# Performance work log

Hardware: AMD Instinct MI355X
Metric: run time of the kernel (lower is better)

The kernel has to match this reference:

```python
import jax, jax.numpy as jnp
from jax import lax

D_MODEL = 1024
BATCH = 8
SEQ = 4096
DEPTH = 4

GRID_W = 64
CTX_LEN = 256
HEAD_DIM = 64
MIX_WIDTH = D_MODEL
CONV_WIDTH_A = D_MODEL // 4
RWKV_WIDTH = 3 * D_MODEL // 8
LRU_WIDTH = MIX_WIDTH - CONV_WIDTH_A - RWKV_WIDTH
RWKV_HEADS = RWKV_WIDTH // HEAD_DIM
LRU_BLOCKS = LRU_WIDTH // HEAD_DIM
W_LORA = 64
A_LORA = 64
G_LORA = 128
RWKV_COLS = 3 * RWKV_WIDTH + W_LORA + A_LORA + G_LORA
IN_COLS = 3 * CONV_WIDTH_A + RWKV_COLS + 2 * LRU_WIDTH
D_FF = 2816
LRU_C = 8.0
LRU_CONV = 4
NORM_EPS = 1e-6
GN_EPS = 64e-5


def rmsnorm(x, g):
    xf = x.astype(jnp.float32)
    y = xf * lax.rsqrt(jnp.mean(xf * xf, axis=-1, keepdims=True) + NORM_EPS)
    return (y * g.astype(jnp.float32)).astype(x.dtype)


def adaln(cvec, w, b):
    return jnp.split(jax.nn.silu(cvec) @ w + b, 9, axis=-1)


def modulate(h, shift, scale):
    return h * (1.0 + scale) + shift


def macaron_ffn(s, m, g, w_gu, w_down):
    h = modulate(rmsnorm(s, g), m[0], m[1])
    gate, up = jnp.split(h @ w_gu, 2, axis=-1)
    return s + 0.5 * m[2] * ((jax.nn.silu(gate) * up) @ w_down)


def shift_seq(u, o):
    if o == 0:
        return u
    t_len = u.shape[-2]
    pad = [(0, 0)] * u.ndim
    if o > 0:
        pad[-2] = (0, o)
        return jnp.pad(u, pad)[..., o:o + t_len, :]
    pad[-2] = (-o, 0)
    return jnp.pad(u, pad)[..., :t_len, :]


def dwconv(u, w, offsets):
    out = w[0] * shift_seq(u, offsets[0])
    for j in range(1, len(offsets)):
        out = out + w[j] * shift_seq(u, offsets[j])
    return out


def to_col_major(t, rows):
    b, s, ch = t.shape
    return t.reshape(b, rows, GRID_W, ch).transpose(0, 2, 1, 3).reshape(b, s, ch)


def from_col_major(t, rows):
    b, s, ch = t.shape
    return t.reshape(b, GRID_W, rows, ch).transpose(0, 2, 1, 3).reshape(b, s, ch)


def short_conv_mixer(p, conv_w, line_len):
    bg, cg, xin = jnp.split(p, 3, axis=-1)
    u = cg * xin
    b, t_len, ch = u.shape
    u = u.reshape(b, t_len // line_len, line_len, ch)
    y = dwconv(u, conv_w, (-1, 0, 1)).reshape(b, t_len, ch)
    return bg * y


def rwkv_scan(s0, r, w, k, v, kk, a, reverse):
    def step(s, inp):
        r_t, w_t, k_t, v_t, kk_t, a_t = inp
        sa = jnp.einsum('bhvk,bhk->bhv', s, -kk_t)
        s = (s * w_t[:, :, None, :] + sa[..., None] * (kk_t * a_t)[:, :, None, :]
             + v_t[..., None] * k_t[:, :, None, :])
        return s, jnp.einsum('bhvk,bhk->bhv', s, r_t)
    xs = tuple(jnp.moveaxis(t, 1, 0) for t in (r, w, k, v, kk, a))
    s_fin, y = lax.scan(step, s0, xs, reverse=reverse)
    return s_fin, jnp.moveaxis(y, 0, 1)


def rwkv_mixer(p, mu, w0, w2, a0, a2, g2, k_k, k_a, r_k, lnx_g, lnx_b, init):
    dt = p.dtype
    bsz, t_len, _ = p.shape
    R = RWKV_WIDTH
    p = p + mu[0] * (shift_seq(p, -1) - p) + mu[1] * (shift_seq(p, 1) - p)
    r, k, v, dw, da, dg = jnp.split(p, [R, 2 * R, 3 * R, 3 * R + W_LORA, 3 * R + W_LORA + A_LORA], axis=-1)

    def heads(t):
        return t.astype(jnp.float32).reshape(bsz, t_len, RWKV_HEADS, HEAD_DIM)

    g = jax.nn.sigmoid(dg) @ g2
    kk = heads(k * k_k)
    kk = kk * lax.rsqrt(jnp.sum(kk * kk, axis=-1, keepdims=True) + 1e-12)
    rh, vh = heads(r), heads(v)
    rk = r_k.astype(jnp.float32).reshape(RWKV_HEADS, HEAD_DIM)
    tw = jnp.tanh(dw)
    ys, bonuses, finals = [], [], []
    for d in range(2):
        w_log = -jax.nn.softplus(-(w0[d] + tw @ w2[d]).astype(jnp.float32)) - 0.5
        decay = jnp.exp(-jnp.exp(w_log))
        a = jax.nn.sigmoid(a0[d] + da @ a2[d])
        kd = heads(k * (1.0 + (a - 1.0) * k_a))
        s_fin, y = rwkv_scan(init[d], rh, heads(decay), kd, vh, kk, heads(a), reverse=(d == 1))
        ys.append(y)
        bonuses.append(jnp.sum(rh * kd * rk, axis=-1, keepdims=True) * vh)
        finals.append(s_fin)
    y_sum = ys[0] + ys[1]
    mean = jnp.mean(y_sum, axis=-1, keepdims=True)
    var = jnp.mean(jnp.square(y_sum - mean), axis=-1, keepdims=True)
    gn = ((y_sum - mean) * lax.rsqrt(var + GN_EPS)).reshape(bsz, t_len, R) * lnx_g + lnx_b
    out = (gn + (bonuses[0] + bonuses[1]).reshape(bsz, t_len, R)) * g
    return out.astype(dt), (finals[0], finals[1])


def block_diag(u, w):
    b, t_len, _ = u.shape
    ub = u.reshape(b, t_len, LRU_BLOCKS, HEAD_DIM)
    return jnp.einsum('btni,nij->btnj', ub, w).reshape(b, t_len, LRU_WIDTH)


def _lru_combine(e1, e2):
    a1, b1 = e1
    a2, b2 = e2
    return a1 * a2, a2 * b1 + b2


def rglru_mixer(p, conv_w, conv_b, w_r, b_r, w_i, b_i, lam, init):
    dt = p.dtype
    xr, gr = jnp.split(p, 2, axis=-1)
    hs, finals = [], []
    for d, offs in enumerate(((-3, -2, -1, 0), (0, 1, 2, 3))):
        u = dwconv(xr, conv_w[d], offs) + conv_b[d]
        rg = jax.nn.sigmoid(block_diag(u, w_r[d]) + b_r[d])
        ig = jax.nn.sigmoid(block_diag(u, w_i[d]) + b_i[d])
        log_a = -LRU_C * (jax.nn.softplus(-lam[d]) * rg).astype(jnp.float32)
        a = jnp.exp(log_a)
        bterm = jnp.sqrt(-jnp.expm1(2.0 * log_a)) * (ig * u).astype(jnp.float32)
        a_cum, h = lax.associative_scan(_lru_combine, (a, bterm), reverse=(d == 1), axis=1)
        h = h + a_cum * init[d][:, None, :]
        hs.append(h)
        finals.append(h[:, -1] if d == 0 else h[:, 0])
    out = jax.nn.gelu(gr) * (hs[0] + hs[1]).astype(dt)
    return out, (finals[0], finals[1])


def token_mixers(p, line_len, conv_a, rwkv_params, lru_params, rwkv_init, lru_init):
    pa, pb, pc = jnp.split(p, [3 * CONV_WIDTH_A, 3 * CONV_WIDTH_A + RWKV_COLS], axis=-1)
    ya = short_conv_mixer(pa, conv_a, line_len)
    yb, rwkv_fin = rwkv_mixer(pb, *rwkv_params, rwkv_init)
    yc, lru_fin = rglru_mixer(pc, *lru_params, lru_init)
    return jnp.concatenate([ya, yb, yc], axis=-1), rwkv_fin, lru_fin


def setup_inputs(seed: int = 0) -> dict:
    key = jax.random.key(seed)
    ks = iter(jax.random.split(key, 48))
    L, D, R, LW = DEPTH, D_MODEL, RWKV_WIDTH, LRU_WIDTH

    def nrm(shape, scale):
        return jax.random.normal(next(ks), shape, jnp.float32) * scale

    def uni(shape, lo, hi):
        return jax.random.uniform(next(ks), shape, jnp.float32, lo, hi)

    lam_a = uni((L, 2, LW), 0.9, 0.999)
    return {
        'x': nrm((BATCH, SEQ, D), 1.0),
        'c': nrm((BATCH, D), 1.0),
        'ctx': nrm((BATCH, CTX_LEN, D), 1.0),
        'c_ctx': nrm((D,), 1.0),
        'w_mod': nrm((L, D, 9 * D), 0.5 * D ** -0.5),
        'b_mod': nrm((L, 9 * D), 0.01),
        'g_ffn1': 1.0 + nrm((L, D), 0.05),
        'w_gu1': nrm((L, D, 2 * D_FF), D ** -0.5),
        'w_down1': nrm((L, D_FF, D), D_FF ** -0.5),
        'g_mix': 1.0 + nrm((L, D), 0.05),
        'w_in': nrm((L, D, IN_COLS), D ** -0.5),
        'conv_a': nrm((L, 3, CONV_WIDTH_A), 3 ** -0.5),
        'rwkv_mu': uni((L, 2, RWKV_COLS), 0.0, 0.5),
        'rwkv_w0': uni((L, 2, R), -4.0, 1.0),
        'rwkv_w2': nrm((L, 2, W_LORA, R), 0.5 * W_LORA ** -0.5),
        'rwkv_a0': nrm((L, 2, R), 0.5),
        'rwkv_a2': nrm((L, 2, A_LORA, R), 0.5 * A_LORA ** -0.5),
        'rwkv_g2': nrm((L, G_LORA, R), G_LORA ** -0.5),
        'rwkv_kk': 0.85 + nrm((L, R), 0.05),
        'rwkv_ka': 1.0 + nrm((L, R), 0.05),
        'rwkv_rk': nrm((L, R), 0.1),
        'rwkv_lnx_g': 1.0 + nrm((L, R), 0.05),
        'rwkv_lnx_b': nrm((L, R), 0.01),
        'lru_conv_w': nrm((L, 2, LRU_CONV, LW), LRU_CONV ** -0.5),
        'lru_conv_b': nrm((L, 2, LW), 0.01),
        'lru_w_r': nrm((L, 2, LRU_BLOCKS, HEAD_DIM, HEAD_DIM), HEAD_DIM ** -0.5),
        'lru_b_r': nrm((L, 2, LW), 0.01),
        'lru_w_i': nrm((L, 2, LRU_BLOCKS, HEAD_DIM, HEAD_DIM), HEAD_DIM ** -0.5),
        'lru_b_i': nrm((L, 2, LW), 0.01),
        'lru_lam': jnp.log(lam_a) - jnp.log1p(-lam_a),
        'w_out': nrm((L, MIX_WIDTH, D), MIX_WIDTH ** -0.5),
        'g_ffn2': 1.0 + nrm((L, D), 0.05),
        'w_gu2': nrm((L, D, 2 * D_FF), D ** -0.5),
        'w_down2': nrm((L, D_FF, D), D_FF ** -0.5),
        'g_final': 1.0 + nrm((D,), 0.05),
    }


def reference(x, c, ctx, c_ctx, w_mod, b_mod, g_ffn1, w_gu1, w_down1, g_mix, w_in, conv_a,
              rwkv_mu, rwkv_w0, rwkv_w2, rwkv_a0, rwkv_a2, rwkv_g2, rwkv_kk, rwkv_ka, rwkv_rk,
              rwkv_lnx_g, rwkv_lnx_b, lru_conv_w, lru_conv_b, lru_w_r, lru_b_r, lru_w_i, lru_b_i,
              lru_lam, w_out, g_ffn2, w_gu2, w_down2, g_final):
    bsz = x.shape[0]
    rows = x.shape[1] // GRID_W
    s_ctx = ctx
    for l in range(DEPTH):
        last = l == DEPTH - 1
        m_lat = [t[:, None, :] for t in adaln(c, w_mod[l], b_mod[l])]
        m_ctx = adaln(c_ctx, w_mod[l], b_mod[l])
        x = macaron_ffn(x, m_lat[0:3], g_ffn1[l], w_gu1[l], w_down1[l])
        s_ctx = macaron_ffn(s_ctx, m_ctx[0:3], g_ffn1[l], w_gu1[l], w_down1[l])
        p_ctx = modulate(rmsnorm(s_ctx, g_mix[l]), m_ctx[3], m_ctx[4]) @ w_in[l]
        p_lat = modulate(rmsnorm(x, g_mix[l]), m_lat[3], m_lat[4]) @ w_in[l]
        col_major = l % 2 == 1
        if col_major:
            p_lat = to_col_major(p_lat, rows)
        line_len = rows if col_major else GRID_W
        rwkv_p = (rwkv_mu[l], rwkv_w0[l], rwkv_w2[l], rwkv_a0[l], rwkv_a2[l], rwkv_g2[l],
                  rwkv_kk[l], rwkv_ka[l], rwkv_rk[l], rwkv_lnx_g[l], rwkv_lnx_b[l])
        lru_p = (lru_conv_w[l], lru_conv_b[l], lru_w_r[l], lru_b_r[l], lru_w_i[l], lru_b_i[l], lru_lam[l])
        rwkv_zero = jnp.zeros((bsz, RWKV_HEADS, HEAD_DIM, HEAD_DIM), jnp.float32)
        lru_zero = jnp.zeros((bsz, LRU_WIDTH), jnp.float32)
        y_ctx, rwkv_fin, lru_fin = token_mixers(p_ctx, s_ctx.shape[1], conv_a[l], rwkv_p, lru_p,
                                                (rwkv_zero, rwkv_zero), (lru_zero, lru_zero))
        y_lat, _, _ = token_mixers(p_lat, line_len, conv_a[l], rwkv_p, lru_p, rwkv_fin, lru_fin)
        if col_major:
            y_lat = from_col_major(y_lat, rows)
        x = x + m_lat[5] * (y_lat @ w_out[l])
        x = macaron_ffn(x, m_lat[6:9], g_ffn2[l], w_gu2[l], w_down2[l])
        if not last:
            s_ctx = s_ctx + m_ctx[5] * (y_ctx @ w_out[l])
            s_ctx = macaron_ffn(s_ctx, m_ctx[6:9], g_ffn2[l], w_gu2[l], w_down2[l])
    return rmsnorm(x, g_final)
```

## Files before the change

kernel.hip:

```cpp
#include <hip/hip_runtime.h>
#include <hip/hip_cooperative_groups.h>
#include <cstdio>
#include <cstdint>
namespace cg = cooperative_groups;
namespace pg8 {
#define PG8_LAS __attribute__((address_space(3)))
typedef unsigned short bf16_t;
typedef short bf16x8 __attribute__((ext_vector_type(8)));
typedef float f32x4 __attribute__((ext_vector_type(4)));
typedef unsigned u32x4 __attribute__((ext_vector_type(4)));
constexpr int BM = 256, BK = 64, HALF = 128, HTB = HALF * BK * 2  , STAGE_BYTES = 8 * HTB, NXCD = 8, WGM = 8;

__host__ __device__ __forceinline__ int lds_byte(int r, int c) { const int st = (r >> 4) * 2 + (c >> 5), rr = r & 15, cc = c & 31, ob = rr * 64 + cc * 2; return st * 1024 + (ob ^ (((ob >> 9) & 1) << 5)); }
__host__ __device__ __forceinline__ void stage_rc(int b, int& R, int& C) { const int st = b / 1024, sb = b % 1024, swz = sb ^ (((sb >> 9) & 1) << 5); R = (st >> 1) * 16 + swz / 64; C = (st & 1) * 32 + (swz % 64) / 2; }
__host__ __device__ __forceinline__ int perm32(int rho) { const int n = rho >> 4, i = rho & 15; return 8 * (i >> 2) + 4 * n + (i & 3); }

struct Unit { int pm, pn; };
struct Gemm { const bf16_t* A; const bf16_t* Bt; int M, N, K; };

struct StaticOrder {
    int nM, nN, nwg, G, c;
    __host__ __device__ void init(int M, int N, int G_, int c_) { nM = M / BM; nN = N / BM; nwg = nM * nN; G = G_; c = c_; }
    __host__ __device__ bool next(int i, Unit& u) const {
        const long L = (long)i * G + c; if (L >= nwg) return false;
        int wgid = (int)L; { const int q = nwg / NXCD, r = nwg % NXCD, xcd = wgid % NXCD, off = wgid / NXCD; wgid = (xcd < r ? xcd * (q + 1) : r * (q + 1) + (xcd - r) * q) + off; }
        const int nig = WGM * nN, gid = wgid / nig, fm = gid * WGM, gsz = (nM - fm) < WGM ? (nM - fm) : WGM;
        u.pm = fm + ((wgid % nig) % gsz); u.pn = (wgid % nig) / gsz; return true;
    }
    __device__ __forceinline__ void a_ready(const Unit&) const {}
    __device__ __forceinline__ void done(const Unit&) const {}
};

template <class Epi, class Sched, bool ALIGN_EPI = false, bool SP2 = false>
__device__ __forceinline__ void gemm_phase(PG8_LAS unsigned char* lds, const Gemm g, const Sched& S, const Epi& E, const int tid) {
    const int wid = __builtin_amdgcn_readfirstlane(tid >> 6), lane = tid & 63, wr = wid >> 2, wc = wid & 3, fr = lane & 15, fq = lane >> 4;
    const int K = g.K, nt = K / BK;
    unsigned voffA[2], voffB[2];
#pragma unroll
    for (int i = 0; i < 2; ++i) { int R, C; stage_rc(tid * 16 + i * 8192, R, C); const int Rb = Epi::PERM ? ((R & ~31) + perm32(R & 31)) : R;
        voffA[i] = (unsigned)(R * K + C) * 2u; voffB[i] = (unsigned)(Rb * K + C) * 2u; }
    const size_t kstep = (size_t)(BK * 2);
    const size_t hstep = (size_t)HALF * K * 2;
    const size_t tstep = 2 * hstep;
    const unsigned ldsw = (unsigned)wid * 1024u;
    const int aoff = lds_byte(wr * 64 + fr, fq * 8), boff = lds_byte(wc * 32 + fr, fq * 8);
#define PG8_SA(b, h) (((b) * 2 + (h)) * HTB)
#define PG8_SB(b, h) ((4 + (b) * 2 + (h)) * HTB)
#define PG8_STAGE(bufoff, gbase, voff) do { _Pragma("unroll") for (int _i = 0; _i < 2; ++_i) \
        __builtin_amdgcn_global_load_lds((const unsigned*)((const char*)(gbase) + (voff)[_i]), (PG8_LAS unsigned*)(lds + (bufoff) + ldsw + _i * 8192), 16, 0, 0); } while (0)
#define PG8_LDA(dst, b, h) do { _Pragma("unroll") for (int m = 0; m < 4; ++m) _Pragma("unroll") for (int k = 0; k < 2; ++k) dst[m][k] = *(const PG8_LAS bf16x8*)(lds + PG8_SA(b, h) + aoff + m * 2048 + k * 1024); } while (0)
#define PG8_LDB(dst, b, h) do { _Pragma("unroll") for (int n = 0; n < 2; ++n) _Pragma("unroll") for (int k = 0; k < 2; ++k) dst[n][k] = *(const PG8_LAS bf16x8*)(lds + PG8_SB(b, h) + boff + n * 2048 + k * 1024); } while (0)
#define PG8_MMA(ai, bj, At, Bt) do { __builtin_amdgcn_s_setprio(1); _Pragma("unroll") for (int m = 0; m < 4; ++m) _Pragma("unroll") for (int n = 0; n < 2; ++n) _Pragma("unroll") for (int k = 0; k < 2; ++k) \
        acc[ai][bj][m][n] = __builtin_amdgcn_mfma_f32_16x16x32_bf16(Bt[n][k], At[m][k], acc[ai][bj][m][n], 0, 0, 0); __builtin_amdgcn_s_setprio(0); } while (0)
#define PG8_WAIT_V(n) asm volatile("s_waitcnt vmcnt(" #n ")" ::: "memory")
#define PG8_WAIT_L(n) asm volatile("s_waitcnt lgkmcnt(" #n ")" ::: "memory")
#define PG8_BAR __builtin_amdgcn_s_barrier()
#define PG8_SCHED __builtin_amdgcn_sched_barrier(0)
    Unit cur, nxt; int ui = 0;
    if (!S.next(0, cur)) return;
    f32x4 acc[2][2][4][2];
#pragma unroll
    for (int a = 0; a < 2; ++a)
#pragma unroll
        for (int b = 0; b < 2; ++b)
#pragma unroll
            for (int m = 0; m < 4; ++m)
#pragma unroll
                for (int n = 0; n < 2; ++n) acc[a][b][m][n] = (f32x4){0.f, 0.f, 0.f, 0.f};
    bf16x8 At[4][2], B0[2][2], B1[2][2];
    const char* cA = (const char*)g.A + (size_t)cur.pm * tstep; const char* cB = (const char*)g.Bt + (size_t)cur.pn * tstep;
    S.a_ready(cur);
    if constexpr (SP2) {
        PG8_STAGE(PG8_SB(0, 0), cB, voffB); PG8_STAGE(PG8_SB(0, 1), cB + hstep, voffB); PG8_STAGE(PG8_SA(0, 0), cA, voffA); PG8_STAGE(PG8_SA(0, 1), cA + hstep, voffA);
        if (wr == 1) PG8_BAR;
        PG8_WAIT_V(2); PG8_BAR;
        PG8_STAGE(PG8_SB(1, 0), cB + kstep, voffB); PG8_STAGE(PG8_SA(1, 0), cA + kstep, voffA); PG8_STAGE(PG8_SB(1, 1), cB + hstep + kstep, voffB);
        PG8_WAIT_V(6); PG8_BAR;
    } else {
        PG8_STAGE(PG8_SB(0, 0), cB, voffB); PG8_STAGE(PG8_SA(0, 0), cA, voffA); PG8_STAGE(PG8_SB(0, 1), cB + hstep, voffB); PG8_STAGE(PG8_SA(0, 1), cA + hstep, voffA);
        if (wr == 1) PG8_BAR;
        PG8_WAIT_V(4); PG8_BAR;
        PG8_STAGE(PG8_SB(1, 0), cB + kstep, voffB); PG8_STAGE(PG8_SA(1, 0), cA + kstep, voffA); PG8_STAGE(PG8_SB(1, 1), cB + hstep + kstep, voffB);
        PG8_WAIT_V(6); PG8_BAR;
    }
    for (;;) {
        const bool has_next = S.next(ui + 1, nxt);
        const char* nA = has_next ? (const char*)g.A + (size_t)nxt.pm * tstep : cA; const char* nB = has_next ? (const char*)g.Bt + (size_t)nxt.pn * tstep : cB;
        for (int t = 0; t < nt; t += 2) {
            const bool last = (t == nt - 2);
            const char* a1 = cA + (size_t)(t + 1) * kstep;
            const char* a2 = last ? nA : cA + (size_t)(t + 2) * kstep; const char* b2 = last ? nB : cB + (size_t)(t + 2) * kstep;
            const char* a3 = a2 + kstep; const char* b3 = b2 + kstep;
            if (last && has_next) S.a_ready(nxt);
            if constexpr (SP2) {
            PG8_LDB(B0, 0, 0); PG8_LDB(B1, 0, 1); PG8_SCHED; PG8_LDA(At, 0, 0); PG8_STAGE(PG8_SA(1, 1), a1 + hstep, voffA);
            PG8_WAIT_V(8); PG8_WAIT_L(0); PG8_BAR; PG8_MMA(0, 0, At, B0); PG8_MMA(0, 1, At, B1); PG8_BAR; PG8_SCHED;
            PG8_LDA(At, 0, 1); PG8_STAGE(PG8_SB(0, 0), b2, voffB); PG8_STAGE(PG8_SB(0, 1), b2 + hstep, voffB); PG8_STAGE(PG8_SA(0, 0), a2, voffA);
            PG8_WAIT_V(8); PG8_WAIT_L(0); PG8_BAR; PG8_MMA(1, 0, At, B0); PG8_MMA(1, 1, At, B1); PG8_BAR; PG8_SCHED;
            PG8_LDB(B0, 1, 0); PG8_LDB(B1, 1, 1); PG8_SCHED; PG8_LDA(At, 1, 0); PG8_STAGE(PG8_SA(0, 1), a2 + hstep, voffA);
            PG8_WAIT_V(8); PG8_WAIT_L(0); PG8_BAR; PG8_MMA(0, 0, At, B0); PG8_MMA(0, 1, At, B1); PG8_BAR; PG8_SCHED;
            PG8_LDA(At, 1, 1); PG8_STAGE(PG8_SB(1, 0), b3, voffB); PG8_STAGE(PG8_SB(1, 1), b3 + hstep, voffB); PG8_STAGE(PG8_SA(1, 0), a3, voffA);
            PG8_WAIT_V(8); PG8_WAIT_L(0); PG8_BAR; PG8_MMA(1, 0, At, B0); PG8_MMA(1, 1, At, B1); PG8_BAR; PG8_SCHED;
            } else {
            PG8_LDB(B0, 0, 0); PG8_SCHED; PG8_LDA(At, 0, 0); PG8_STAGE(PG8_SA(1, 1), a1 + hstep, voffA);
            PG8_WAIT_L(8); PG8_BAR; PG8_WAIT_L(0); PG8_MMA(0, 0, At, B0); PG8_BAR; PG8_SCHED;
            PG8_LDB(B1, 0, 1); PG8_STAGE(PG8_SB(0, 0), b2, voffB);
            PG8_BAR; PG8_WAIT_L(0); PG8_MMA(0, 1, At, B1); PG8_BAR;
            PG8_LDA(At, 0, 1); PG8_STAGE(PG8_SA(0, 0), a2, voffA);
            PG8_BAR; PG8_WAIT_L(0); PG8_MMA(1, 0, At, B0); PG8_BAR; PG8_SCHED;
            PG8_STAGE(PG8_SB(0, 1), b2 + hstep, voffB);
// ... 235 lines not shown
struct WS {
    float* mods; float* xrctx; bf16* wt; bf16* wt2; bf16* H; bf16* P; bf16* ACT;
    bf16 *scb, *sc_r, *sc_v, *sc_kk, *dgs;
};
__device__ __forceinline__ WS make_ws(unsigned char* ws) {
    WS w; w.mods = (float*)(ws + WS_MODS); w.xrctx = (float*)(ws + WS_XRCTX); w.wt = (bf16*)(ws + WS_WT); w.wt2 = (bf16*)(ws + WS_WT2); w.H = (bf16*)(ws + WS_H); w.P = (bf16*)(ws + WS_A); w.ACT = (bf16*)(ws + WS_A);
    bf16* b = (bf16*)(ws + WS_B);
    w.scb = b; w.sc_r = b; w.sc_v = b + SC_ELEMS; w.sc_kk = b + 2 * SC_ELEMS; w.dgs = b + 9 * SC_ELEMS;
    return w;
}

__device__ __forceinline__ void mods_phase(const int bx, const int G, CArgsP A, const WS& W, LAS unsigned char* lds, int tid, int lane, int wave) {
    LAS float* sl = (LAS float*)lds;
    LAS float* part = sl + 9 * 1024;
    const float* c = A->in[I_C]; const float* cctx = A->in[I_CCTX];
    for (int i = tid; i < 9216; i += NTHR) { const int r = i >> 10, k = i & 1023; const float v = r < 8 ? c[r * 1024 + k] : cctx[k]; sl[i] = siluf_(v); }
    __syncthreads();
    for (int item = bx; item < 288; item += G) {
        const int l = item / 72, cgp = item % 72;
        const float* Wp = A->in[I_WMOD] + (size_t)l * 1024 * 9216 + cgp * 128 + lane * 2;
        float acc[9][2];
#pragma unroll
        for (int r = 0; r < 9; ++r) { acc[r][0] = 0.f; acc[r][1] = 0.f; }
#pragma unroll 8
        for (int kk = 0; kk < 128; ++kk) {
            const int k = wave * 128 + kk;
            const f32x2 w = *(const f32x2*)(Wp + (size_t)k * 9216);
#pragma unroll
            for (int r = 0; r < 9; ++r) { const float s = sl[r * 1024 + k]; acc[r][0] += s * w.x; acc[r][1] += s * w.y; }
        }
#pragma unroll
        for (int r = 0; r < 9; ++r) { part[(wave * 9 + r) * 128 + lane * 2] = acc[r][0]; part[(wave * 9 + r) * 128 + lane * 2 + 1] = acc[r][1]; }
        __syncthreads();
        for (int o = tid; o < 1152; o += NTHR) {
            const int r = o >> 7, cc = o & 127; float s = A->in[I_BMOD][l * 9216 + cgp * 128 + cc];
#pragma unroll
            for (int w8 = 0; w8 < 8; ++w8) s += part[(w8 * 9 + r) * 128 + cc];
            W.mods[(size_t)(l * 9 + r) * 9216 + cgp * 128 + cc] = s;
        }
        __syncthreads();
    }
}

__device__ __forceinline__ void transpose_item(const float* Wsrc, int K, int N, bf16* WT, int kb, int n0, int drow0, LAS float* scr, int lane) {
    const int k0 = 64 * kb;
    float tv[32];
#pragma unroll
    for (int i = 0; i < 32; ++i) tv[i] = Wsrc[(size_t)(k0 + 2 * i + (lane >> 5)) * N + n0 + (lane & 31)];
#pragma unroll
    for (int i = 0; i < 32; ++i) scr[(2 * i + (lane >> 5)) * 33 + (lane & 31)] = tv[i];
    asm volatile("s_waitcnt lgkmcnt(0)" ::: "memory");
    const int c = lane & 7;
#pragma unroll
    for (int j = 0; j < 4; ++j) { const int n = (lane >> 3) + 8 * j; const LAS float* s = scr + (8 * c) * 33 + n;
        v4u o; o.x = pk2(s[0 * 33], s[1 * 33]); o.y = pk2(s[2 * 33], s[3 * 33]); o.z = pk2(s[4 * 33], s[5 * 33]); o.w = pk2(s[6 * 33], s[7 * 33]);
        *(v4u*)(WT + (size_t)(drow0 + n) * K + k0 + 8 * c) = o; }
    asm volatile("s_waitcnt lgkmcnt(0)" ::: "memory");
}
__device__ __forceinline__ int gu_drow(int n0) { return n0 < DFF ? 256 * (n0 >> 7) + (n0 & 127) : 256 * ((n0 - DFF) >> 7) + 128 + ((n0 - DFF) & 127); }
__device__ __forceinline__ void convert_phase(const int bx, const int G, CArgsP A, bf16* wtd, int l, LAS unsigned char* lds, int lane, int wave) {
    LAS float* scr = (LAS float*)(lds + wave * 16384);
    const int gw = bx * NWAVES + wave, NGW = G * NWAVES;
    constexpr int I_GU = (D / 64) * (2 * DFF / 32), I_DN = (DFF / 64) * (D / 32), I_IN = (D / 64) * (INC / 32), I_OUT = (D / 64) * (D / 32);
    constexpr int NITEMS = 2 * I_GU + 2 * I_DN + I_IN + I_OUT;
    for (int it = gw; it < NITEMS; it += NGW) {
        int r = it;
        if (r < I_GU) { const int nblk = 2 * DFF / 32, kb = r / nblk, n0 = (r % nblk) * 32; transpose_item(A->in[I_WGU1] + (size_t)l * D * 2 * DFF, D, 2 * DFF, wtd + WT_GU1, kb, n0, gu_drow(n0), scr, lane); continue; } r -= I_GU;
        if (r < I_GU) { const int nblk = 2 * DFF / 32, kb = r / nblk, n0 = (r % nblk) * 32; transpose_item(A->in[I_WGU2] + (size_t)l * D * 2 * DFF, D, 2 * DFF, wtd + WT_GU2, kb, n0, gu_drow(n0), scr, lane); continue; } r -= I_GU;
        if (r < I_DN) { const int nblk = D / 32, kb = r / nblk, n0 = (r % nblk) * 32; transpose_item(A->in[I_WDOWN1] + (size_t)l * DFF * D, DFF, D, wtd + WT_DOWN1, kb, n0, n0, scr, lane); continue; } r -= I_DN;
        if (r < I_DN) { const int nblk = D / 32, kb = r / nblk, n0 = (r % nblk) * 32; transpose_item(A->in[I_WDOWN2] + (size_t)l * DFF * D, DFF, D, wtd + WT_DOWN2, kb, n0, n0, scr, lane); continue; } r -= I_DN;
        if (r < I_IN) { const int nblk = INC / 32, kb = r / nblk, n0 = (r % nblk) * 32; transpose_item(A->in[I_WIN] + (size_t)l * D * INC, D, INC, wtd + WT_IN, kb, n0, n0, scr, lane); continue; } r -= I_IN;
        { const int nblk = D / 32, kb = r / nblk, n0 = (r % nblk) * 32; transpose_item(A->in[I_WOUT] + (size_t)l * D * D, D, D, wtd + WT_OUT, kb, n0, n0, scr, lane); }
    }
    for (int idx = (bx * NWAVES + wave) * 64 + lane; idx < LORA_N * LORA_K; idx += G * NTHR) {
        const int n = idx % LORA_N, k = idx / LORA_N, kind = n / 384, c = n - kind * 384;
        float v = 0.f;
        if (kind < 2) { if (k < 64) v = A->in[I_W2][((size_t)(l * 2 + kind) * 64 + k) * RW + c]; }
        else if (kind < 4) { if (k >= 64 && k < 128) v = A->in[I_A2][((size_t)(l * 2 + kind - 2) * 64 + (k - 64)) * RW + c]; }
        else if (kind == 4) { if (k >= 128) v = A->in[I_G2][((size_t)l * 128 + (k - 128)) * RW + c]; }
        wtd[WT_LORA + (size_t)n * LORA_K + k] = (bf16)f2bf(v);
    }
}

__device__ __forceinline__ void norm_phase(const int bx, const int G, const float* lat, const float* ctxp, const float* g, const float* mods_l, int ishift, int iscale, bf16* H, int nrows, int lane, int wave) {
    const int gw = bx * NWAVES + wave, NGW = G * NWAVES;
    for (int r0 = gw; r0 < nrows; r0 += 2 * NGW) {
        const int r1 = r0 + NGW < nrows ? r0 + NGW : r0;
        const float* xa = r0 < MLAT ? lat + (size_t)r0 * D : ctxp + (size_t)(r0 - MLAT) * D;
        const float* xb = r1 < MLAT ? lat + (size_t)r1 * D : ctxp + (size_t)(r1 - MLAT) * D;
        f32x4 va[4], vb[4]; float sa = 0.f, sb = 0.f;
#pragma unroll
        for (int j = 0; j < 4; ++j) { va[j] = *(const f32x4*)(xa + (lane + 64 * j) * 4); vb[j] = *(const f32x4*)(xb + (lane + 64 * j) * 4); }
#pragma unroll
        for (int j = 0; j < 4; ++j) { sa += (va[j].x * va[j].x + va[j].y * va[j].y) + (va[j].z * va[j].z + va[j].w * va[j].w); sb += (vb[j].x * vb[j].x + vb[j].y * vb[j].y) + (vb[j].z * vb[j].z + vb[j].w * vb[j].w); }
        sa = wave_sum(sa); sb = wave_sum(sb);
        const float rsa = rsqrtf(sa * (1.0f / D) + 1e-6f), rsb = rsqrtf(sb * (1.0f / D) + 1e-6f);
        const int ba = r0 < MLAT ? (r0 >> 12) : 8, bb = r1 < MLAT ? (r1 >> 12) : 8;
        const float* sha = mods_l + (size_t)ba * 9216 + ishift * 1024; const float* sca = mods_l + (size_t)ba * 9216 + iscale * 1024;
        const float* shb = mods_l + (size_t)bb * 9216 + ishift * 1024; const float* scb2 = mods_l + (size_t)bb * 9216 + iscale * 1024;
#pragma unroll
        for (int j = 0; j < 4; ++j) {
            const int col = (lane + 64 * j) * 4;
            const f32x4 gg = *(const f32x4*)(g + col);
            { const f32x4 s4 = *(const f32x4*)(sha + col), c4 = *(const f32x4*)(sca + col); const f32x4 h = (va[j] * rsa) * gg * (c4 + 1.0f) + s4;
              v2u o; o.x = pk2(h.x, h.y); o.y = pk2(h.z, h.w); *(v2u*)(H + (size_t)r0 * D + col) = o; }
            if (r1 != r0) { const f32x4 s4 = *(const f32x4*)(shb + col), c4 = *(const f32x4*)(scb2 + col); const f32x4 h = (vb[j] * rsb) * gg * (c4 + 1.0f) + s4;
              v2u o; o.x = pk2(h.x, h.y); o.y = pk2(h.z, h.w); *(v2u*)(H + (size_t)r1 * D + col) = o; }
        }
    }
}
__device__ __forceinline__ void final_norm_phase(const int bx, const int G, float* xo, const float* g, int lane, int wave) {
    const int gw = bx * NWAVES + wave, NGW = G * NWAVES;
    for (int r0 = gw; r0 < MLAT; r0 += 2 * NGW) {
        const int r1 = r0 + NGW < MLAT ? r0 + NGW : r0;
        float* xa = xo + (size_t)r0 * D; float* xb = xo + (size_t)r1 * D;
        f32x4 va[4], vb[4]; float sa = 0.f, sb = 0.f;
#pragma unroll
        for (int j = 0; j < 4; ++j) { va[j] = *(const f32x4*)(xa + (lane + 64 * j) * 4); vb[j] = *(const f32x4*)(xb + (lane + 64 * j) * 4); }
#pragma unroll
        for (int j = 0; j < 4; ++j) { sa += (va[j].x * va[j].x + va[j].y * va[j].y) + (va[j].z * va[j].z + va[j].w * va[j].w); sb += (vb[j].x * vb[j].x + vb[j].y * vb[j].y) + (vb[j].z * vb[j].z + vb[j].w * vb[j].w); }
        sa = wave_sum(sa); sb = wave_sum(sb);
        const float rsa = rsqrtf(sa * (1.0f / D) + 1e-6f), rsb = rsqrtf(sb * (1.0f / D) + 1e-6f);
#pragma unroll
        for (int j = 0; j < 4; ++j) { const int col = (lane + 64 * j) * 4; const f32x4 gg = *(const f32x4*)(g + col);
            *(f32x4*)(xa + col) = (va[j] * rsa) * gg; if (r1 != r0) *(f32x4*)(xb + col) = (vb[j] * rsb) * gg; }
    }
}

__device__ __forceinline__ void pre_item(int it, int& i, int& col) {
    if (it < 2304) { const int seg = it / 768, r = it - seg * 768; i = r / 48; col = seg * 384 + (r % 48) * 8; }
    else if (it < 2560) { const int r = it - 2304; i = (r & 127) >> 3; col = 1152 + (r >> 7) * 64 + (r & 7) * 8; }
    else { const int r = it - 2560; i = r >> 4; col = 1280 + (r & 15) * 8; }
}
__device__ __forceinline__ void pre_phase(const int bx, const int G, CArgsP A, const WS& W, int l, LAS unsigned char* lds, int tid, int lane, int wave) {
    LAS float* k_s = (LAS float*)lds;
    const int odd = l & 1;
    const float* mu0 = A->in[I_MU] + (size_t)l * 2 * RC; const float* mu1 = mu0 + RC;
    const float* kkp = A->in[I_KK] + l * RW;
    bf16* AP = (bf16*)((unsigned char*)W.H + HB_AP); bf16* KT = (bf16*)((unsigned char*)W.H + HB_KT);
    for (int tile = bx; tile < NB * (QLEN / 16); tile += G) {
        const int b = tile / (QLEN / 16), q0 = (tile % (QLEN / 16)) * 16;
        const int seq_lo = q0 < CTX ? 0 : CTX, seq_hi = q0 < CTX ? CTX : QLEN;
        for (int pass = 0; pass < 2; ++pass) {
            v4u rc[3], rp[3], rn[3];
#pragma unroll
            for (int u = 0; u < 3; ++u) { const int it0 = tid + NTHR * (pass * 3 + u), it = it0 < 16 * 176 ? it0 : 16 * 176 - 1;
                int i, col; pre_item(it, i, col); const int q = q0 + i;
                const int qp = q - 1 >= seq_lo ? q - 1 : q, qn = q + 1 < seq_hi ? q + 1 : q;
                rc[u] = *(const v4u*)(W.P + (size_t)row_of(b, q, odd) * INCP + PC_RW + col);
                rp[u] = *(const v4u*)(W.P + (size_t)row_of(b, qp, odd) * INCP + PC_RW + col);
                rn[u] = *(const v4u*)(W.P + (size_t)row_of(b, qn, odd) * INCP + PC_RW + col); }
#pragma unroll
            for (int u = 0; u < 3; ++u) { const int it0 = tid + NTHR * (pass * 3 + u);
                if (it0 < 16 * 176) {
                    int i, col; pre_item(it0, i, col); const int q = q0 + i;
                    const size_t pos = (size_t)b * QLEN + q;
                    float cur[8], prv[8], nxt[8], ps[8];
                    unpack8(rc[u], cur); unpack8(rp[u], prv); unpack8(rn[u], nxt);
                    const float mp = q - 1 >= seq_lo ? 1.f : 0.f, mn = q + 1 < seq_hi ? 1.f : 0.f;
#pragma unroll
                    for (int e = 0; e < 8; ++e) ps[e] = cur[e] + mu0[col + e] * (prv[e] * mp - cur[e]) + mu1[col + e] * (nxt[e] * mn - cur[e]);
                    if (col < 384) *(v4u*)(W.sc_r + pos * RW + col) = pack8(ps);
                    else if (col < 768) {
#pragma unroll
                        for (int e = 0; e < 8; ++e) k_s[i * 384 + col - 384 + e] = ps[e];
                        *(v4u*)(KT + pos * RW + (col - 384)) = pack8(ps); }
                    else if (col < 1152) *(v4u*)(W.sc_v + pos * RW + (col - 768)) = pack8(ps);
                    else if (col < 1216) {
#pragma unroll
// ... 244 lines not shown
#pragma unroll
            for (int e = 0; e < 8; ++e) y0[e] = (y0[e] * rstd * lng[c + e] + lnb[c + e] + bon * vv[e]) * gg[e];
            *(v4u*)(Y + row * D + 256 + c) = pack8(y0);
        }
#pragma unroll
        for (int u = 0; u < 2; ++u) { const int it = tid + NTHR * u;
            if (it < 16 * 48) { const int i = it / 48, col = (it % 48) * 8; const size_t row = row_of(b, q0 + i, odd);
                float gr[8], o[8]; unpack8(grv[u], gr);
#pragma unroll
                for (int e = 0; e < 8; ++e) o[e] = gelu_tanh(gr[e]) * hs[i * 384 + col + e];
                *(v4u*)(Y + row * D + 640 + col) = pack8(o); } }
        __syncthreads();
    }
}

#define XB_TMO      128
#define XB_XCNT(j)  (256  + 64 * (j))
#define XB_XSUB(j)  (1280 + 64 * (j))
#define XB_XGEN(j)  (2304 + 64 * (j))
#define XB_TOP      3328
#define XB_TOPGEN   3392
#define XCD_BAR_WORDS 3456
#define XB_SPIN_CAP (1u << 18)

__device__ __forceinline__ unsigned xb_ld(unsigned* p)              { return __hip_atomic_load(p, __ATOMIC_RELAXED, __HIP_MEMORY_SCOPE_AGENT); }
__device__ __forceinline__ unsigned xb_add(unsigned* p, unsigned v) { return __hip_atomic_fetch_add(p, v, __ATOMIC_RELAXED, __HIP_MEMORY_SCOPE_AGENT); }
__device__ __forceinline__ unsigned xb_xcc_id() { return (unsigned)__builtin_amdgcn_s_getreg((3 << 11) | 20) & 0xFu; }
#define XB_SPIN(cond, bar) do { unsigned _sp = 0; while (cond) { __builtin_amdgcn_s_sleep(1); \
    if ((++_sp & 255u) == 0u) { if (xb_ld(&(bar)[XB_TMO])) break; if (_sp > XB_SPIN_CAP) { atomicAdd(&(bar)[XB_TMO], 1u); break; } } } } while (0)

struct XcdBarrier {
    unsigned* bar; unsigned x;
    volatile LAS unsigned* st;
};

__device__ __forceinline__ XcdBarrier xcd_barrier_post(unsigned* bar, volatile LAS unsigned* st) {
    XcdBarrier b; b.bar = bar; b.x = xb_xcc_id(); b.st = st;
    if (threadIdx.x == 0) (void)xb_add(&bar[XB_XCNT(b.x)], 1u);
    return b;
}
__device__ __forceinline__ void xcd_barrier_complete(unsigned* bar, unsigned x, unsigned& nloc, unsigned& nx) {
    const unsigned G = gridDim.x * gridDim.y * gridDim.z;
    unsigned sum, cnt, mine, sp = 0u;
    for (;;) {
        sum = 0u; cnt = 0u; mine = 0u;
#pragma unroll
        for (unsigned j = 0; j < 16; ++j) { const unsigned c = xb_ld(&bar[XB_XCNT(j)]); sum += c; cnt += (c > 0u) ? 1u : 0u; mine = (j == x) ? c : mine; }
        if (sum == G) break;
        __builtin_amdgcn_s_sleep(1);
        if ((++sp & 255u) == 0u) { if (xb_ld(&bar[XB_TMO])) break; if (sp > XB_SPIN_CAP) { atomicAdd(&bar[XB_TMO], 1u); break; } }
    }
    nloc = mine > 0u ? mine : 1u; nx = cnt > 0u ? cnt : 1u;
}

__device__ __forceinline__ void xcd_barrier(const XcdBarrier& b) {
    asm volatile("s_waitcnt vmcnt(0)" ::: "memory");
    __syncthreads();
    if (threadIdx.x == 0) {
        unsigned* bar = b.bar;
        __builtin_amdgcn_s_waitcnt(0);
        unsigned nloc = b.st[0], nx = b.st[1];
        if (nloc == 0u) { xcd_barrier_complete(bar, b.x, nloc, nx); b.st[0] = nloc; b.st[1] = nx; }
        const unsigned old = xb_add(&bar[XB_XSUB(b.x)], 1u);
        const unsigned gen = old / nloc;
        if (old + 1u == (gen + 1u) * nloc) {
            __builtin_amdgcn_fence(__ATOMIC_RELEASE, "agent");
            asm volatile("s_waitcnt vmcnt(0)" ::: "memory");
            const unsigned og = xb_add(&bar[XB_TOP], 1u);
            const unsigned tg = og / nx;
            if (og + 1u == (tg + 1u) * nx) xb_add(&bar[XB_TOPGEN], 1u);
            else XB_SPIN(xb_ld(&bar[XB_TOPGEN]) == tg, bar);
            __builtin_amdgcn_fence(__ATOMIC_ACQUIRE, "agent");
            xb_add(&bar[XB_XGEN(b.x)], 1u);
            asm volatile("s_waitcnt vmcnt(0)" ::: "memory");
        } else {
            XB_SPIN(xb_ld(&bar[XB_XGEN(b.x)]) == gen, bar);
            __builtin_amdgcn_fence(__ATOMIC_ACQUIRE, "agent");
            asm volatile("s_waitcnt vmcnt(0)" ::: "memory");
        }
    }
    __syncthreads();
}

constexpr int PH_PER_LAYER = 13, N_PHASES = 1 + DEPTH * PH_PER_LAYER + 1;
__global__ void __launch_bounds__(NTHR, 2) fwd_megakernel(Args A0) {
    extern __shared__ __attribute__((aligned(16))) unsigned char lds_raw[];
    LAS unsigned char* lds = (LAS unsigned char*)lds_raw;
    cg::grid_group grid = cg::this_grid();
    const int ph_lo = A0.ph_lo, ph_hi = A0.ph_hi;
    volatile LAS unsigned* bst = (volatile LAS unsigned*)(lds + 131072);
    if (threadIdx.x < 2) bst[threadIdx.x] = 0u;
    __syncthreads();
    const XcdBarrier xbar = xcd_barrier_post((unsigned*)(A0.ws + WS_BAR), bst);
    const int wave0 = __builtin_amdgcn_readfirstlane((int)threadIdx.x >> 6);
    bool rep_done = false; (void)rep_done;
    for (int ph = ph_lo; ph < ph_hi; ++ph) {
        CArgsP A = (CArgsP)__builtin_amdgcn_kernarg_segment_ptr();
        asm volatile("" : "+s"(A) :: "memory");
        int G = gridDim.x, bx = blockIdx.x, wave = wave0;
        asm volatile("" : "+s"(G), "+s"(bx), "+s"(wave));
#define IDS() int lane; asm volatile("v_mbcnt_lo_u32_b32 %0, -1, 0\n\tv_mbcnt_hi_u32_b32 %0, -1, %0" : "=v"(lane)); const int tid = wave * 64 + lane; (void)tid
        const WS W = make_ws(A->ws);
        if (ph == 0) { IDS(); mods_phase(bx, G, A, W, lds, tid, lane, wave); convert_phase(bx, G, A, W.wt, 0, lds, lane, wave); }
        else if (ph == N_PHASES - 1) { IDS(); final_norm_phase(bx, G, A->out, A->in[I_GFINAL], lane, wave); }
        else {
            const int l = (ph - 1) / PH_PER_LAYER, s = (ph - 1) % PH_PER_LAYER; const bool last = (l == DEPTH - 1);
            const float* mods_l = W.mods + (size_t)l * 9 * 9216;
            const bf16* WTL = (l & 1) ? W.wt2 : W.wt;
            const float* xlat = A->out; const float* xctx = W.xrctx;
            if (s == 0) { IDS();
                norm_phase(bx, G, l == 0 ? A->in[I_X] : xlat, l == 0 ? A->in[I_CTX] : xctx, A->in[I_GFFN1] + l * D, mods_l, 0, 1, W.H, MTOT, lane, wave);
            } else if (s == 1 || s == 11) { IDS();
                pg8::Gemm g{W.H, WTL + (s == 1 ? WT_GU1 : WT_GU2), (s == 11 && last) ? MLAT : MTOT, 2 * DFF, D}; pg8::StaticOrder S; S.init(g.M, g.N, G, bx);
                EpiSwiGLU E{W.ACT};
                pg8::gemm_phase<EpiSwiGLU, pg8::StaticOrder, true, true>(lds, g, S, E, tid);
            } else if (s == 2 || s == 9 || s == 12) { IDS();
                pg8::Gemm g{s == 9 ? W.H : W.ACT, WTL + (s == 2 ? WT_DOWN1 : s == 9 ? WT_OUT : WT_DOWN2), (s != 2 && last) ? MLAT : MTOT, D, s == 9 ? D : DFF};
                pg8::StaticOrder S; S.init(g.M, g.N, G, bx);
                const bool first = (l == 0 && s == 2);
                EpiResid E{first ? A->in[I_X] : xlat, first ? A->in[I_CTX] : xctx, A->out, W.xrctx, mods_l + (s == 2 ? 2 : s == 9 ? 5 : 8) * 1024, s == 9 ? 1.0f : 0.5f};
                pg8::gemm_phase<EpiResid, pg8::StaticOrder, true, true>(lds, g, S, E, tid);
            } else if (s == 3) { IDS();
                norm_phase(bx, G, xlat, xctx, A->in[I_GMIX] + l * D, mods_l, 3, 4, W.H, MTOT, lane, wave);
            } else if (s == 4) { IDS();
                pg8::Gemm g{W.H, WTL + WT_IN, MTOT, INCP, D}; pg8::StaticOrder S; S.init(g.M, g.N, G, bx);
                EpiP E{W.P, INCP};
                pg8::gemm_phase<EpiP, pg8::StaticOrder, true, true>(lds, g, S, E, tid);
            } else if (s == 5) { IDS();
                pre_phase(bx, G, A, W, l, lds, tid, lane, wave);
            } else if (s == 6) { IDS();
                int Kl = LORA_K, Nl = LORA_N; asm volatile("" : "+s"(Kl), "+s"(Nl));
                pg8::Gemm g{(const bf16*)((const unsigned char*)W.H + HB_AP), WTL + WT_LORA, MTOT, Nl, Kl}; pg8::StaticOrder S; S.init(g.M, g.N, G, bx);
                EpiLora E{A->in[I_W0] + l * 2 * RW, A->in[I_A0] + l * 2 * RW, A->in[I_KA] + l * RW, (const bf16*)((const unsigned char*)W.H + HB_KT), W.sc_kk, W.scb, W.P, l & 1};
                pg8::gemm_phase<EpiLora, pg8::StaticOrder, true, true>(lds, g, S, E, tid);
            } else if (s == 7) { IDS();
                for (int u = bx; u < 240; u += G) {
                    if (u < 192) rwkv_scan_phase(W, l, u, lds, tid, lane, wave); else lru_scan_phase(A, W, l, u - 192, lds, tid, lane, wave);
                    __syncthreads();
                }
                if (!last) {
                    if (G > 240) { if (bx >= 240) convert_phase(bx - 240, G - 240, A, ((l + 1) & 1) ? W.wt2 : W.wt, l + 1, lds, lane, wave); }
                    else convert_phase(bx, G, A, ((l + 1) & 1) ? W.wt2 : W.wt, l + 1, lds, lane, wave);
                }
            } else if (s == 8) { IDS();
                post_phase(bx, G, A, W, l, lds, tid, lane, wave);
            } else if (s == 10) { IDS();
                norm_phase(bx, G, xlat, xctx, A->in[I_GFFN2] + l * D, mods_l, 6, 7, W.H, last ? MLAT : MTOT, lane, wave);
            }
        }
#ifdef PROBE_REP_S
        if (ph > 0 && ph < N_PHASES - 1 && ((ph - 1) % PH_PER_LAYER) == PROBE_REP_S && !rep_done) { rep_done = true; grid.sync(); --ph; continue; }
        rep_done = false;
#endif
        if (ph + 1 < ph_hi) { if (ph == ph_lo) grid.sync(); else xcd_barrier(xbar); }
    }
}

#ifndef MK_MULTI
#define MK_MULTI 0
#endif
extern "C" void kernel_launch(void* const* d_in, const int* in_sizes, int n_in, void* d_out, int out_size, void* d_ws, size_t ws_size, hipStream_t stream) {
    static int grid = 0;
    if (grid == 0) {
        if (n_in != N_IN || out_size != MLAT * D || ws_size < WS_END) { fprintf(stderr, "kernel_launch: unexpected shapes (n_in %d out %d ws %zu)\n", n_in, out_size, ws_size); grid = -1; return; }
        int dev = 0, cus = 0, per_cu = 0;
        (void)hipGetDevice(&dev); (void)hipDeviceGetAttribute(&cus, hipDeviceAttributeMultiprocessorCount, dev);
        if (hipFuncSetAttribute((const void*)fwd_megakernel, hipFuncAttributeMaxDynamicSharedMemorySize, LDS_BYTES) != hipSuccess) { fprintf(stderr, "kernel_launch: hipFuncSetAttribute failed\n"); grid = -1; return; }
        if (hipOccupancyMaxActiveBlocksPerMultiprocessor(&per_cu, (const void*)fwd_megakernel, NTHR, LDS_BYTES) != hipSuccess || per_cu < 1) { fprintf(stderr, "kernel_launch: occupancy query says %d\n", per_cu); per_cu = 1; }
        (void)hipGetLastError();
        grid = cus * 1;
        if (grid <= 0) grid = 256;
    }
    if (grid < 0) return;
    if (hipMemsetAsync((unsigned char*)d_ws + WS_BAR, 0, WS_BAR_BYTES, stream) != hipSuccess) { fprintf(stderr, "kernel_launch: memset of the barrier words failed\n"); return; }
    Args a{};
    for (int i = 0; i < N_IN; ++i) a.in[i] = (const float*)d_in[i];
    a.out = (float*)d_out; a.ws = (unsigned char*)d_ws;
#if MK_MULTI
    for (int ph = 0; ph < N_PHASES; ++ph) { a.ph_lo = ph; a.ph_hi = ph + 1; hipLaunchKernelGGL(fwd_megakernel, dim3(grid), dim3(NTHR), LDS_BYTES, stream, a); }
#else
    a.ph_lo = 0; a.ph_hi = N_PHASES;
    void* args[] = {&a};
    hipError_t e = hipLaunchCooperativeKernel((const void*)fwd_megakernel, dim3(grid), dim3(NTHR), args, LDS_BYTES, stream);
    if (e != hipSuccess) fprintf(stderr, "kernel_launch: cooperative launch failed: %s (grid %d)\n", hipGetErrorString(e), grid);
#endif
}
```

Measured before the change: 10.24 ms.

## Split residual GEMMs into latent and context parts overlapped with following norms

Each residual-projection GEMM (down1, out, down2) is split into a latent-row phase and a context-row phase. The context GEMM runs on a small subset of blocks (NCTXB) while the remaining blocks concurrently run the next RMSNorm/modulate phase on the latent rows. The latent norm then only has to wait for the latent GEMM, and the context norm is deferred to the following phase. This cuts the idle time of grid-wide barriers and the tail of small GEMMs. The cost is more phases per layer (16 instead of 13), so more barriers, and the context GEMM runs on only 32 blocks.

```diff
diff --git a/kernel.hip b/kernel.hip
--- a/kernel.hip
+++ b/kernel.hip
@@ -19,13 +19,13 @@
 struct Gemm { const bf16_t* A; const bf16_t* Bt; int M, N, K; };
 
 struct StaticOrder {
-    int nM, nN, nwg, G, c;
-    __host__ __device__ void init(int M, int N, int G_, int c_) { nM = M / BM; nN = N / BM; nwg = nM * nN; G = G_; c = c_; }
+    int nM, nN, nwg, G, c, pm_off;
+    __host__ __device__ void init(int M, int N, int G_, int c_, int off_ = 0) { nM = M / BM; nN = N / BM; nwg = nM * nN; G = G_; c = c_; pm_off = off_; }
     __host__ __device__ bool next(int i, Unit& u) const {
         const long L = (long)i * G + c; if (L >= nwg) return false;
         int wgid = (int)L; { const int q = nwg / NXCD, r = nwg % NXCD, xcd = wgid % NXCD, off = wgid / NXCD; wgid = (xcd < r ? xcd * (q + 1) : r * (q + 1) + (xcd - r) * q) + off; }
         const int nig = WGM * nN, gid = wgid / nig, fm = gid * WGM, gsz = (nM - fm) < WGM ? (nM - fm) : WGM;
-        u.pm = fm + ((wgid % nig) % gsz); u.pn = (wgid % nig) / gsz; return true;
+        u.pm = fm + ((wgid % nig) % gsz) + pm_off; u.pn = (wgid % nig) / gsz; return true;
     }
     __device__ __forceinline__ void a_ready(const Unit&) const {}
     __device__ __forceinline__ void done(const Unit&) const {}
@@ -427,9 +427,9 @@
     }
 }
 
-__device__ __forceinline__ void norm_phase(const int bx, const int G, const float* lat, const float* ctxp, const float* g, const float* mods_l, int ishift, int iscale, bf16* H, int nrows, int lane, int wave) {
+__device__ __forceinline__ void norm_phase(const int bx, const int G, const float* lat, const float* ctxp, const float* g, const float* mods_l, int ishift, int iscale, bf16* H, int row_lo, int nrows, int lane, int wave) {
     const int gw = bx * NWAVES + wave, NGW = G * NWAVES;
-    for (int r0 = gw; r0 < nrows; r0 += 2 * NGW) {
+    for (int r0 = row_lo + gw; r0 < nrows; r0 += 2 * NGW) {
         const int r1 = r0 + NGW < nrows ? r0 + NGW : r0;
         const float* xa = r0 < MLAT ? lat + (size_t)r0 * D : ctxp + (size_t)(r0 - MLAT) * D;
         const float* xb = r1 < MLAT ? lat + (size_t)r1 * D : ctxp + (size_t)(r1 - MLAT) * D;
@@ -840,7 +840,8 @@
     __syncthreads();
 }
 
-constexpr int PH_PER_LAYER = 13, N_PHASES = 1 + DEPTH * PH_PER_LAYER + 1;
+constexpr int NCTXB = 32;
+constexpr int PH_PER_LAYER = 16, N_PHASES = 1 + DEPTH * PH_PER_LAYER + 1;
 __global__ void __launch_bounds__(NTHR, 2) fwd_megakernel(Args A0) {
     extern __shared__ __attribute__((aligned(16))) unsigned char lds_raw[];
     LAS unsigned char* lds = (LAS unsigned char*)lds_raw;
@@ -863,35 +864,46 @@
         else if (ph == N_PHASES - 1) { IDS(); final_norm_phase(bx, G, A->out, A->in[I_GFINAL], lane, wave); }
         else {
             const int l = (ph - 1) / PH_PER_LAYER, s = (ph - 1) % PH_PER_LAYER; const bool last = (l == DEPTH - 1);
+            if ((s == 1 && l == 0) || (s == 13 && last)) continue;
             const float* mods_l = W.mods + (size_t)l * 9 * 9216;
             const bf16* WTL = (l & 1) ? W.wt2 : W.wt;
             const float* xlat = A->out; const float* xctx = W.xrctx;
-            if (s == 0) { IDS();
-                norm_phase(bx, G, l == 0 ? A->in[I_X] : xlat, l == 0 ? A->in[I_CTX] : xctx, A->in[I_GFFN1] + l * D, mods_l, 0, 1, W.H, MTOT, lane, wave);
-            } else if (s == 1 || s == 11) { IDS();
-                pg8::Gemm g{W.H, WTL + (s == 1 ? WT_GU1 : WT_GU2), (s == 11 && last) ? MLAT : MTOT, 2 * DFF, D}; pg8::StaticOrder S; S.init(g.M, g.N, G, bx);
+            int gk = 0, gl = l; bool gctx = false;
+            if (s == 3) gk = 1; else if (s == 4) { gk = 1; gctx = true; } else if (s == 11) gk = 2; else if (s == 12 && !last) { gk = 2; gctx = true; }
+            else if (s == 15) gk = 3; else if (s == 0 && l > 0) { gk = 3; gctx = true; gl = l - 1; }
+            const int nk = (s == 0 || s == 1) ? 1 : ((s == 4 || s == 5) ? 2 : ((s == 12 || s == 13) ? 3 : 0));
+            const bool split = gk != 0 && gctx && G > 2 * NCTXB;
+            if (gk != 0 && (!gctx || !split || bx < NCTXB)) { IDS();
+                const float* mods_g = W.mods + (size_t)gl * 9 * 9216; const bf16* WTG = (gl & 1) ? W.wt2 : W.wt;
+                pg8::Gemm g{gk == 2 ? W.H : W.ACT, WTG + (gk == 1 ? WT_DOWN1 : gk == 2 ? WT_OUT : WT_DOWN2), gctx ? MCTX : MLAT, D, gk == 2 ? D : DFF};
+                pg8::StaticOrder S; S.init(g.M, g.N, (gctx && split) ? NCTXB : G, bx, gctx ? MLAT / 256 : 0);
+                const bool first = (gl == 0 && gk == 1);
+                EpiResid E{first ? A->in[I_X] : xlat, first ? A->in[I_CTX] : xctx, A->out, W.xrctx, mods_g + (gk == 1 ? 2 : gk == 2 ? 5 : 8) * 1024, gk == 2 ? 1.0f : 0.5f};
+                pg8::gemm_phase<EpiResid, pg8::StaticOrder, true, true>(lds, g, S, E, tid);
+            }
+            if (nk != 0 && !(split && bx < NCTXB)) { IDS();
+                const bool l0 = (l == 0 && s == 0);
+                const bool ctxrows = (s == 1 || s == 5 || s == 13);
+                const int row_lo = ctxrows ? MLAT : 0, row_hi = (ctxrows || l0) ? MTOT : MLAT;
+                const float* gsrc = nk == 1 ? A->in[I_GFFN1] + l * D : (nk == 2 ? A->in[I_GMIX] + l * D : A->in[I_GFFN2] + l * D);
+                norm_phase(split ? bx - NCTXB : bx, split ? G - NCTXB : G, l0 ? A->in[I_X] : xlat, l0 ? A->in[I_CTX] : xctx, gsrc, mods_l, (nk - 1) * 3, (nk - 1) * 3 + 1, W.H, row_lo, row_hi, lane, wave);
+            }
+            if (s == 2 || s == 14) { IDS();
+                pg8::Gemm g{W.H, WTL + (s == 2 ? WT_GU1 : WT_GU2), (s == 14 && last) ? MLAT : MTOT, 2 * DFF, D}; pg8::StaticOrder S; S.init(g.M, g.N, G, bx);
                 EpiSwiGLU E{W.ACT};
                 pg8::gemm_phase<EpiSwiGLU, pg8::StaticOrder, true, true>(lds, g, S, E, tid);
-            } else if (s == 2 || s == 9 || s == 12) { IDS();
-                pg8::Gemm g{s == 9 ? W.H : W.ACT, WTL + (s == 2 ? WT_DOWN1 : s == 9 ? WT_OUT : WT_DOWN2), (s != 2 && last) ? MLAT : MTOT, D, s == 9 ? D : DFF};
-                pg8::StaticOrder S; S.init(g.M, g.N, G, bx);
-                const bool first = (l == 0 && s == 2);
-                EpiResid E{first ? A->in[I_X] : xlat, first ? A->in[I_CTX] : xctx, A->out, W.xrctx, mods_l + (s == 2 ? 2 : s == 9 ? 5 : 8) * 1024, s == 9 ? 1.0f : 0.5f};
-                pg8::gemm_phase<EpiResid, pg8::StaticOrder, true, true>(lds, g, S, E, tid);
-            } else if (s == 3) { IDS();
-                norm_phase(bx, G, xlat, xctx, A->in[I_GMIX] + l * D, mods_l, 3, 4, W.H, MTOT, lane, wave);
-            } else if (s == 4) { IDS();
+            } else if (s == 6) { IDS();
                 pg8::Gemm g{W.H, WTL + WT_IN, MTOT, INCP, D}; pg8::StaticOrder S; S.init(g.M, g.N, G, bx);
                 EpiP E{W.P, INCP};
                 pg8::gemm_phase<EpiP, pg8::StaticOrder, true, true>(lds, g, S, E, tid);
-            } else if (s == 5) { IDS();
+            } else if (s == 7) { IDS();
                 pre_phase(bx, G, A, W, l, lds, tid, lane, wave);
-            } else if (s == 6) { IDS();
+            } else if (s == 8) { IDS();
                 int Kl = LORA_K, Nl = LORA_N; asm volatile("" : "+s"(Kl), "+s"(Nl));
                 pg8::Gemm g{(const bf16*)((const unsigned char*)W.H + HB_AP), WTL + WT_LORA, MTOT, Nl, Kl}; pg8::StaticOrder S; S.init(g.M, g.N, G, bx);
                 EpiLora E{A->in[I_W0] + l * 2 * RW, A->in[I_A0] + l * 2 * RW, A->in[I_KA] + l * RW, (const bf16*)((const unsigned char*)W.H + HB_KT), W.sc_kk, W.scb, W.P, l & 1};
                 pg8::gemm_phase<EpiLora, pg8::StaticOrder, true, true>(lds, g, S, E, tid);
-            } else if (s == 7) { IDS();
+            } else if (s == 9) { IDS();
                 for (int u = bx; u < 240; u += G) {
                     if (u < 192) rwkv_scan_phase(W, l, u, lds, tid, lane, wave); else lru_scan_phase(A, W, l, u - 192, lds, tid, lane, wave);
                     __syncthreads();
@@ -900,10 +912,8 @@
                     if (G > 240) { if (bx >= 240) convert_phase(bx - 240, G - 240, A, ((l + 1) & 1) ? W.wt2 : W.wt, l + 1, lds, lane, wave); }
                     else convert_phase(bx, G, A, ((l + 1) & 1) ? W.wt2 : W.wt, l + 1, lds, lane, wave);
                 }
-            } else if (s == 8) { IDS();
+            } else if (s == 10) { IDS();
                 post_phase(bx, G, A, W, l, lds, tid, lane, wave);
-            } else if (s == 10) { IDS();
-                norm_phase(bx, G, xlat, xctx, A->in[I_GFFN2] + l * D, mods_l, 6, 7, W.H, last ? MLAT : MTOT, lane, wave);
             }
         }
 #ifdef PROBE_REP_S
```

Result: no change. 10.10 ms (-1.4%).
